# Kernel optimization log

Hardware: AMD Instinct MI355X
Metric: run time of the kernel (lower is better)

Reference implementation:

```python
"""Hybrid decoder trunk: DEPTH layers of a Griffin-style parallel-branch hybrid block.

Per layer (pre-RMSNorm everywhere, plain residual adds):
  x += 0.5 * SwiGLU_1(rms(x))                                   (macaron half-step FFN)
  u  = rms(x); P = u @ W_in   (one combined projection, columns partitioned among
       pool groups | RG-LRU input | RG-LRU gelu gate | FoX q,k,v | FoX forget logits | merge gates)
  A  = multi-scale causal pooling (windows 2,4,8,16 per channel group) - x, per-group linear, scale
  B  = causal depthwise conv(4) -> RG-LRU scan, times gelu gate
  C  = forgetting attention (softmax + cumulative log-forget bias), 128-query blocks
  x += (sig(gA)*A@Ua + sig(gB)*B@Ub + sig(gC)*C@Uc) @ W_o      (per-channel sigmoid merge)
  x += CrossAttn(rms(x), rms(mem))                              (4 heads into 256 memory tokens)
  x += 0.5 * SwiGLU_2(rms(x))
Final RMSNorm.

Inputs: x (BATCH, SEQ, D_MODEL) f32, mem (BATCH, 256, D_MODEL) f32, per-layer weights stacked on a
leading DEPTH axis. Output: (BATCH, SEQ, D_MODEL).
"""
import jax, jax.numpy as jnp
from jax import lax

D_MODEL = 1024
BATCH = 2
SEQ = 8192
DEPTH = 2

N_MEM = 256
POOL_WINDOWS = (2, 4, 8, 16)
POOL_GROUPS = 4
POOL_W = D_MODEL // 2
POOL_GW = POOL_W // POOL_GROUPS
LRU_W = D_MODEL
LRU_HEADS = 8
LRU_HD = LRU_W // LRU_HEADS
CONV_W = 4
LRU_C = 8.0
FOX_HEADS = 8
FOX_HD = 64
FOX_W = FOX_HEADS * FOX_HD
Q_BLOCK = 128
X_HEADS = 4
X_HD = D_MODEL // X_HEADS
D_FF = ((8 * D_MODEL // 3 + 127) // 128) * 128
N_BRANCH = 3
EPS = 1e-6
IN_SIZES = (POOL_W, LRU_W, LRU_W, FOX_W, FOX_W, FOX_W, FOX_HEADS, N_BRANCH * D_MODEL)
IN_W = sum(IN_SIZES)


def rmsnorm(x, g):
    xf = x.astype(jnp.float32)
    y = xf * lax.rsqrt(jnp.mean(xf * xf, axis=-1, keepdims=True) + EPS)
    return (y * g.astype(jnp.float32)).astype(x.dtype)


def swiglu(h, w_in, w_out):
    a, b = jnp.split(h @ w_in, 2, axis=-1)
    return (jax.nn.silu(a) * b) @ w_out


def pool_mixer(xa, w_grp, scale):
    B, S, _ = xa.shape
    xf = xa.astype(jnp.float32)
    cs = jnp.pad(jnp.cumsum(xf, axis=1), ((0, 0), (1, 0), (0, 0)))
    pos = jnp.arange(1, S + 1, dtype=jnp.float32)
    outs = []
    for g, w in enumerate(POOL_WINDOWS):
        c = cs[:, :, g * POOL_GW:(g + 1) * POOL_GW]
        lo = jnp.pad(c[:, :S + 1 - w], ((0, 0), (w - 1, 0), (0, 0)))
        cnt = jnp.minimum(pos, float(w))[None, :, None]
        outs.append((c[:, 1:] - lo) / cnt)
    mean = jnp.concatenate(outs, axis=-1)
    d = (mean - xf).astype(xa.dtype).reshape(B, S, POOL_GROUPS, POOL_GW)
    y = jnp.einsum('bsgc,gcd->bsgd', d, w_grp).reshape(B, S, POOL_W)
    return y * scale


def causal_depthwise_conv(x, w, b):
    S = x.shape[1]
    xp = jnp.pad(x, ((0, 0), (CONV_W - 1, 0), (0, 0)))
    y = b
    for k in range(CONV_W):
        y = y + xp[:, k:k + S] * w[k]
    return y


def rglru(xb, w_a, b_a, w_x, b_x, lam):
    B, S, _ = xb.shape
    xh = xb.reshape(B, S, LRU_HEADS, LRU_HD)
    r = jax.nn.sigmoid(jnp.einsum('bshc,hcd->bshd', xh, w_a).reshape(B, S, LRU_W) + b_a)
    i = jax.nn.sigmoid(jnp.einsum('bshc,hcd->bshd', xh, w_x).reshape(B, S, LRU_W) + b_x)
    log_a = -LRU_C * r.astype(jnp.float32) * jax.nn.softplus(-lam.astype(jnp.float32))
    a = jnp.exp(log_a)
    mult = jnp.sqrt(-jnp.expm1(2.0 * log_a))
    u = mult * (i * xb).astype(jnp.float32)

    def combine(l, rr):
        a1, b1 = l
        a2, b2 = rr
        return a1 * a2, a2 * b1 + b2

    _, h = lax.associative_scan(combine, (a, u), axis=1)
    return h.astype(xb.dtype)


def forgetting_attention(q, k, v, logf):
    B, S, _ = q.shape
    nb = S // Q_BLOCK
    q = q.reshape(B, S, FOX_HEADS, FOX_HD).transpose(0, 2, 1, 3)
    k = k.reshape(B, S, FOX_HEADS, FOX_HD).transpose(0, 2, 1, 3)
    v = v.reshape(B, S, FOX_HEADS, FOX_HD).transpose(0, 2, 1, 3)
    c = jnp.cumsum(logf.astype(jnp.float32), axis=1).transpose(0, 2, 1)
    qb = q.reshape(B, FOX_HEADS, nb, Q_BLOCK, FOX_HD).transpose(2, 0, 1, 3, 4)
    cb = c.reshape(B, FOX_HEADS, nb, Q_BLOCK).transpose(2, 0, 1, 3)
    starts = jnp.arange(nb, dtype=jnp.int32) * Q_BLOCK
    kpos = jnp.arange(S, dtype=jnp.int32)
    scale = FOX_HD ** -0.5

    def block(args):
        qi, ci, start = args
        s = jnp.einsum('bhqd,bhkd->bhqk', qi, k).astype(jnp.float32) * scale
        s = s + ci[..., None] - c[:, :, None, :]
        qpos = start + jnp.arange(Q_BLOCK, dtype=jnp.int32)
        s = jnp.where(kpos[None, :] <= qpos[:, None], s, -jnp.inf)
        p = jax.nn.softmax(s, axis=-1).astype(v.dtype)
        return jnp.einsum('bhqk,bhkd->bhqd', p, v)

    o = lax.map(block, (qb, cb, starts))
    return o.transpose(1, 0, 3, 2, 4).reshape(B, S, FOX_W)


def memory_cross_attention(h, m, w_q, w_kv, w_o):
    B, S, _ = h.shape
    q = (h @ w_q).reshape(B, S, X_HEADS, X_HD)
    k, v = jnp.split(m @ w_kv, 2, axis=-1)
    k = k.reshape(B, -1, X_HEADS, X_HD)
    v = v.reshape(B, -1, X_HEADS, X_HD)
    s = jnp.einsum('bshd,bmhd->bhsm', q, k).astype(jnp.float32) * (X_HD ** -0.5)
    p = jax.nn.softmax(s, axis=-1).astype(v.dtype)
    o = jnp.einsum('bhsm,bmhd->bshd', p, v).reshape(B, S, D_MODEL)
    return o @ w_o


def setup_inputs(seed: int = 0) -> dict:
    key = jax.random.key(seed)
    ks = iter(jax.random.split(key, 64))
    f32 = jnp.float32

    def dense(shape, fan_in):
        return jax.random.normal(next(ks), shape, f32) * (fan_in ** -0.5)

    def gain(shape):
        return 1.0 + 0.02 * jax.random.normal(next(ks), shape, f32)

    def bias(shape, s=0.01):
        return s * jax.random.normal(next(ks), shape, f32)

    L, D = DEPTH, D_MODEL
    a0 = jax.random.uniform(next(ks), (L, LRU_W), f32, 0.9, 0.999)
    s0 = a0 ** (1.0 / LRU_C)
    lru_lambda = jnp.log(s0) - jnp.log1p(-s0)
    return {
        "x": jax.random.normal(next(ks), (BATCH, SEQ, D), f32),
        "mem": jax.random.normal(next(ks), (BATCH, N_MEM, D), f32),
        "g_ffn1": gain((L, D)),
        "w_ffn1_in": dense((L, D, 2 * D_FF), D),
        "w_ffn1_out": dense((L, D_FF, D), D_FF),
        "g_mix": gain((L, D)),
        "w_in": dense((L, D, IN_W), D),
        "b_f": 2.0 + 0.5 * jax.random.normal(next(ks), (L, FOX_HEADS), f32),
        "b_gate": bias((L, N_BRANCH * D)),
        "w_pool": dense((L, POOL_GROUPS, POOL_GW, POOL_GW), POOL_GW),
        "pool_scale": gain((L, POOL_W)),
        "w_up_a": dense((L, POOL_W, D), POOL_W),
        "conv_w": dense((L, CONV_W, LRU_W), CONV_W),
        "conv_b": bias((L, LRU_W)),
        "w_rg_a": dense((L, LRU_HEADS, LRU_HD, LRU_HD), LRU_HD),
        "b_rg_a": bias((L, LRU_W)),
        "w_rg_x": dense((L, LRU_HEADS, LRU_HD, LRU_HD), LRU_HD),
        "b_rg_x": bias((L, LRU_W)),
        "lru_lambda": lru_lambda,
        "w_up_b": dense((L, LRU_W, D), LRU_W),
        "w_up_c": dense((L, FOX_W, D), FOX_W),
        "w_o": dense((L, D, D), D),
        "g_cross": gain((L, D)),
        "g_mem": gain((L, D)),
        "w_xq": dense((L, D, D), D),
        "w_xkv": dense((L, D, 2 * D), D),
        "w_xo": dense((L, D, D), D),
        "g_ffn2": gain((L, D)),
        "w_ffn2_in": dense((L, D, 2 * D_FF), D),
        "w_ffn2_out": dense((L, D_FF, D), D_FF),
        "g_final": gain((D,)),
    }


def reference(x, mem, g_ffn1, w_ffn1_in, w_ffn1_out, g_mix, w_in, b_f, b_gate, w_pool, pool_scale,
              w_up_a, conv_w, conv_b, w_rg_a, b_rg_a, w_rg_x, b_rg_x, lru_lambda, w_up_b, w_up_c, w_o,
              g_cross, g_mem, w_xq, w_xkv, w_xo, g_ffn2, w_ffn2_in, w_ffn2_out, g_final):
    B, S, D = x.shape
    offs = []
    acc = 0
    for n in IN_SIZES[:-1]:
        acc += n
        offs.append(acc)
    for l in range(DEPTH):
        x = x + 0.5 * swiglu(rmsnorm(x, g_ffn1[l]), w_ffn1_in[l], w_ffn1_out[l])
        u = rmsnorm(x, g_mix[l])
        xa, xb, gb, q, k, v, fl, gl = jnp.split(u @ w_in[l], offs, axis=-1)
        y_a = pool_mixer(xa, w_pool[l], pool_scale[l]) @ w_up_a[l]
        xb = causal_depthwise_conv(xb, conv_w[l], conv_b[l])
        h_b = rglru(xb, w_rg_a[l], b_rg_a[l], w_rg_x[l], b_rg_x[l], lru_lambda[l])
        y_b = (h_b * jax.nn.gelu(gb)) @ w_up_b[l]
        logf = jax.nn.log_sigmoid((fl + b_f[l]).astype(jnp.float32))
        y_c = forgetting_attention(q, k, v, logf) @ w_up_c[l]
        g = jax.nn.sigmoid(gl + b_gate[l]).reshape(B, S, N_BRANCH, D)
        merged = g[:, :, 0] * y_a + g[:, :, 1] * y_b + g[:, :, 2] * y_c
        x = x + merged @ w_o[l]
        x = x + memory_cross_attention(rmsnorm(x, g_cross[l]), rmsnorm(mem, g_mem[l]),
                                       w_xq[l], w_xkv[l], w_xo[l])
        x = x + 0.5 * swiglu(rmsnorm(x, g_ffn2[l]), w_ffn2_in[l], w_ffn2_out[l])
    return rmsnorm(x, g_final)
```

## Files before the change

### kernel.hip

```cpp
#include <hip/hip_runtime.h>
#include <hip/hip_cooperative_groups.h>
#include <cstdio>
#include <cstdint>
namespace cg = cooperative_groups;
namespace pg8 {
#define PG8_LAS __attribute__((address_space(3)))
typedef unsigned short bf16_t;
typedef short bf16x8 __attribute__((ext_vector_type(8)));
typedef float f32x4 __attribute__((ext_vector_type(4)));
typedef unsigned u32x4 __attribute__((ext_vector_type(4)));
constexpr int BM = 256, BK = 64, HALF = 128, HTB = HALF * BK * 2  , STAGE_BYTES = 8 * HTB, NXCD = 8, WGM = 8;

__host__ __device__ __forceinline__ int lds_byte(int r, int c) { const int st = (r >> 4) * 2 + (c >> 5), rr = r & 15, cc = c & 31, ob = rr * 64 + cc * 2; return st * 1024 + (ob ^ (((ob >> 9) & 1) << 5)); }
__host__ __device__ __forceinline__ void stage_rc(int b, int& R, int& C) { const int st = b / 1024, sb = b % 1024, swz = sb ^ (((sb >> 9) & 1) << 5); R = (st >> 1) * 16 + swz / 64; C = (st & 1) * 32 + (swz % 64) / 2; }
__host__ __device__ __forceinline__ int perm32(int rho) { const int n = rho >> 4, i = rho & 15; return 8 * (i >> 2) + 4 * n + (i & 3); }

struct Unit { int pm, pn; };
struct Gemm { const bf16_t* A; const bf16_t* Bt; int M, N, K, lda, ldb, a_pn_off; };

struct StaticOrder {
    int nM, nN, nwg, G, c;
    __host__ __device__ __forceinline__ void init(int M, int N, int G_, int c_) { nM = M / BM; nN = N / BM; nwg = nM * nN; G = G_; c = c_; }
    __host__ __device__ __forceinline__ bool next(int i, Unit& u) const {
        const long L = (long)i * G + c; if (L >= nwg) return false;
// ... 2 lines not shown
        u.pm = fm + ((wgid % nig) % gsz); u.pn = (wgid % nig) / gsz; return true;
    }
    __device__ __forceinline__ void a_ready(const Unit&) const {}
    __device__ __forceinline__ void done(const Unit&) const {}
};

__device__ __forceinline__ unsigned cvt_pk_bf16(float lo, float hi) { unsigned r; asm volatile("v_cvt_pk_bf16_f32 %0, %1, %2" : "=v"(r) : "v"(lo), "v"(hi)); return r; }
__device__ __forceinline__ float bperm(float v, int srclane) { return __int_as_float(__builtin_amdgcn_ds_bpermute(srclane << 2, __float_as_int(v))); }
typedef float f32x2 __attribute__((ext_vector_type(2)));
typedef unsigned u32x2 __attribute__((ext_vector_type(2)));
__device__ __forceinline__ float fsig(float v) { return __builtin_amdgcn_rcpf(1.f + __expf(-v)); }
__device__ __forceinline__ float fsilu(float v) { return v * fsig(v); }
__device__ __forceinline__ float fgelu_tanh(float v) { return v * fsig(1.5957691216057308f * (v + 0.044715f * v * v * v)); }
__device__ __forceinline__ float bf_lo(unsigned w) { return __uint_as_float(w << 16); }
__device__ __forceinline__ float bf_hi(unsigned w) { return __uint_as_float(w & 0xffff0000u); }
__device__ __forceinline__ float rstd_of(const float* ss, int row) { const f32x4* p = (const f32x4*)(ss + (size_t)row * 16); const f32x4 a = p[0], b = p[1], c = p[2], d = p[3];
    const float s = ((a[0] + a[1]) + (a[2] + a[3])) + ((b[0] + b[1]) + (b[2] + b[3])) + (((c[0] + c[1]) + (c[2] + c[3])) + ((d[0] + d[1]) + (d[2] + d[3]))); return rsqrtf(s * (1.0f / 1024.0f) + 1e-6f); }
__device__ __forceinline__ u32x4 pack8(const f32x4 v0, const f32x4 v1) { u32x4 w; w.x = cvt_pk_bf16(v0[0], v0[1]); w.y = cvt_pk_bf16(v0[2], v0[3]); w.z = cvt_pk_bf16(v1[0], v1[1]); w.w = cvt_pk_bf16(v1[2], v1[3]); return w; }

struct OneUnit { int pm, pn;
    __device__ __forceinline__ bool next(int i, Unit& u) const { if (i) return false; u.pm = pm; u.pn = pn; return true; }
    __device__ __forceinline__ void a_ready(const Unit&) const {}
    __device__ __forceinline__ void done(const Unit&) const {} };

struct EpiSwiglu { static constexpr bool PERM = true, AFTER_DRAIN = false; bf16_t* H; const float* ss; int ldh;
    __device__ __forceinline__ void operator()(const f32x4 (&acc)[2][2][4][2], const Unit& u, int wr, int wc, int fr, int fq) const {
        const int row0 = u.pm * BM + wr * 64 + fr, col0 = u.pn * HALF + wc * 32 + 8 * fq;
#pragma unroll
        for (int ai = 0; ai < 2; ++ai)
#pragma unroll
            for (int m = 0; m < 4; ++m) { const int row = row0 + ai * HALF + m * 16; const float rs = rstd_of(ss, row);
                f32x4 o0, o1;
#pragma unroll
                for (int i = 0; i < 4; ++i) { o0[i] = fsilu(acc[ai][0][m][0][i] * rs) * (acc[ai][1][m][0][i] * rs); o1[i] = fsilu(acc[ai][0][m][1][i] * rs) * (acc[ai][1][m][1][i] * rs); }
                *(u32x4*)(H + (size_t)row * ldh + col0) = pack8(o0, o1); __builtin_amdgcn_sched_barrier(0); }
    }
};
struct EpiResid { static constexpr bool PERM = false, AFTER_DRAIN = false; float* x; bf16_t* xb; float* ss; float scale;
    __device__ __forceinline__ void operator()(const f32x4 (&acc)[2][2][4][2], const Unit& u, int wr, int wc, int fr, int fq) const {
        float scl = scale; asm volatile("" : "+v"(scl)); const int row0 = u.pm * BM + wr * 64 + fr, col0 = u.pn * BM + wc * 32 + 4 * fq;
#pragma unroll
        for (int ai = 0; ai < 2; ++ai)
#pragma unroll
            for (int m = 0; m < 4; ++m) { const int row = row0 + ai * HALF + m * 16; float q = 0.f;
#pragma unroll
                for (int bj = 0; bj < 2; ++bj)
#pragma unroll
                    for (int n = 0; n < 2; ++n) { const size_t off = (size_t)row * 1024 + col0 + bj * HALF + n * 16;
                        f32x4 v = *(const f32x4*)(x + off) + acc[ai][bj][m][n] * scl; *(f32x4*)(x + off) = v;
                        u32x2 w; w.x = cvt_pk_bf16(v[0], v[1]); w.y = cvt_pk_bf16(v[2], v[3]); *(u32x2*)(xb + off) = w;
                        q += (v[0] * v[0] + v[1] * v[1]) + (v[2] * v[2] + v[3] * v[3]); }
                q += bperm(q, (fr + 16 * fq) ^ 16); q += bperm(q, (fr + 16 * fq) ^ 32);
                if (fq == 0) ss[(size_t)row * 16 + u.pn * 4 + wc] = q; }
    }
};
struct EpiRs { static constexpr bool PERM = true, AFTER_DRAIN = false; bf16_t* O; int ldc; const float* ss; float sc;
    __device__ __forceinline__ void operator()(const f32x4 (&acc)[2][2][4][2], const Unit& u, int wr, int wc, int fr, int fq) const {
        const int row0 = u.pm * BM + wr * 64 + fr, col0 = u.pn * BM + wc * 32 + 8 * fq;
#pragma unroll
        for (int ai = 0; ai < 2; ++ai)
#pragma unroll
            for (int m = 0; m < 4; ++m) { const int row = row0 + ai * HALF + m * 16; const float rs = (ss ? rstd_of(ss, row) : 1.f) * sc;
#pragma unroll
                for (int bj = 0; bj < 2; ++bj) *(u32x4*)(O + (size_t)row * ldc + col0 + bj * HALF) = pack8(acc[ai][bj][m][0] * rs, acc[ai][bj][m][1] * rs); }
    }
};
struct EpiWin { static constexpr bool PERM = true, AFTER_DRAIN = false; bf16_t *xa, *xl, *gg, *q, *k, *v; const float* ss; float qscale;
    __device__ __forceinline__ void operator()(const f32x4 (&acc)[2][2][4][2], const Unit& u, int wr, int wc, int fr, int fq) const {
        const int pn = u.pn; bf16_t* dst; int ld, ct; float sc = 1.f; bool act = false;
        if (pn < 2) { dst = xa; ld = 512; ct = pn; } else if (pn < 6) { dst = xl; ld = 1024; ct = pn - 2; } else if (pn < 10) { dst = gg; ld = 1024; ct = pn - 6; act = true; }
        else if (pn < 12) { dst = q; ld = 512; ct = pn - 10; sc = qscale; } else if (pn < 14) { dst = k; ld = 512; ct = pn - 12; } else { dst = v; ld = 512; ct = pn - 14; }
        const int row0 = u.pm * BM + wr * 64 + fr, col0 = ct * BM + wc * 32 + 8 * fq;
#pragma unroll
        for (int ai = 0; ai < 2; ++ai)
#pragma unroll
            for (int m = 0; m < 4; ++m) { const int row = row0 + ai * HALF + m * 16; const float rs = rstd_of(ss, row) * sc;
#pragma unroll
                for (int bj = 0; bj < 2; ++bj) { f32x4 v0 = acc[ai][bj][m][0] * rs, v1 = acc[ai][bj][m][1] * rs;
                    if (act) {
#pragma unroll
                        for (int i = 0; i < 4; ++i) { v0[i] = fgelu_tanh(v0[i]); v1[i] = fgelu_tanh(v1[i]); } }
                    *(u32x4*)(dst + (size_t)row * ld + col0 + bj * HALF) = pack8(v0, v1); __builtin_amdgcn_sched_barrier(0); } }
    }
};
struct EpiGate { static constexpr bool PERM = true, AFTER_DRAIN = false; bf16_t* stash; const float* bg; const float* ss;
    __device__ __forceinline__ void operator()(const f32x4 (&acc)[2][2][4][2], const Unit& u, int wr, int wc, int fr, int fq) const {
        const int row0 = u.pm * BM + wr * 64 + fr, col0 = u.pn * BM + wc * 32 + 8 * fq; int tid_o = threadIdx.x; asm volatile("" : "+v"(tid_o)); const int tid = tid_o;
        f32x4 bv[2][2];
#pragma unroll
        for (int bj = 0; bj < 2; ++bj)
#pragma unroll
            for (int n = 0; n < 2; ++n) bv[bj][n] = *(const f32x4*)(bg + col0 + bj * HALF + 4 * n);
#pragma unroll
        for (int ai = 0; ai < 2; ++ai)
#pragma unroll
            for (int m = 0; m < 4; ++m) { const int row = row0 + ai * HALF + m * 16; const float rs = rstd_of(ss, row);
#pragma unroll
                for (int bj = 0; bj < 2; ++bj) { f32x4 v0 = acc[ai][bj][m][0] * rs + bv[bj][0], v1 = acc[ai][bj][m][1] * rs + bv[bj][1];
#pragma unroll
                    for (int i = 0; i < 4; ++i) { v0[i] = fsig(v0[i]); v1[i] = fsig(v1[i]); }
                    *(u32x4*)(stash + ((size_t)((ai * 4 + m) * 2 + bj) * 512 + tid) * 8) = pack8(v0, v1); __builtin_amdgcn_sched_barrier(0); } }
    }
};
struct EpiMerge { static constexpr bool PERM = true, AFTER_DRAIN = false; const bf16_t* stash; bf16_t* mg; int first;
    __device__ __forceinline__ void operator()(const f32x4 (&acc)[2][2][4][2], const Unit& u, int wr, int wc, int fr, int fq) const {
        const int row0 = u.pm * BM + wr * 64 + fr, col0 = u.pn * BM + wc * 32 + 8 * fq; int tid_o = threadIdx.x; asm volatile("" : "+v"(tid_o)); const int tid = tid_o;
#pragma unroll
        for (int ai = 0; ai < 2; ++ai)
#pragma unroll
            for (int m = 0; m < 4; ++m) { const int row = row0 + ai * HALF + m * 16;
#pragma unroll
                for (int bj = 0; bj < 2; ++bj) { const u32x4 gw = *(const u32x4*)(stash + ((size_t)((ai * 4 + m) * 2 + bj) * 512 + tid) * 8);
                    bf16_t* p = mg + (size_t)row * 1024 + col0 + bj * HALF;
                    f32x4 v0 = acc[ai][bj][m][0], v1 = acc[ai][bj][m][1];
                    v0[0] *= bf_lo(gw.x); v0[1] *= bf_hi(gw.x); v0[2] *= bf_lo(gw.y); v0[3] *= bf_hi(gw.y); v1[0] *= bf_lo(gw.z); v1[1] *= bf_hi(gw.z); v1[2] *= bf_lo(gw.w); v1[3] *= bf_hi(gw.w);
                    if (!first) { const u32x4 ow = *(const u32x4*)p;
                        v0[0] += bf_lo(ow.x); v0[1] += bf_hi(ow.x); v0[2] += bf_lo(ow.y); v0[3] += bf_hi(ow.y); v1[0] += bf_lo(ow.z); v1[1] += bf_hi(ow.z); v1[2] += bf_lo(ow.w); v1[3] += bf_hi(ow.w); }
                    *(u32x4*)p = pack8(v0, v1); __builtin_amdgcn_sched_barrier(0); } }
    }
};
struct EpiKV { static constexpr bool PERM = true, AFTER_DRAIN = false; bf16_t* kx; bf16_t* vt;
    __device__ __forceinline__ void operator()(const f32x4 (&acc)[2][2][4][2], const Unit& u, int wr, int wc, int fr, int fq) const {
        if (u.pn < 4) { const int row0 = u.pm * BM + wr * 64 + fr, col0 = u.pn * BM + wc * 32 + 8 * fq;
#pragma unroll
            for (int ai = 0; ai < 2; ++ai)
#pragma unroll
                for (int m = 0; m < 4; ++m)
#pragma unroll
                    for (int bj = 0; bj < 2; ++bj) *(u32x4*)(kx + (size_t)(row0 + ai * HALF + m * 16) * 1024 + col0 + bj * HALF) = pack8(acc[ai][bj][m][0], acc[ai][bj][m][1]);
        } else { const int h = u.pn - 4, b = u.pm; bf16_t* base = vt + (size_t)(b * 4 + h) * 65536;
#pragma unroll
            for (int ai = 0; ai < 2; ++ai)
#pragma unroll
// ... 357 lines not shown
    { float* wfl = (float*)(ws + WS_WFL);
      for (int it = gw * 64 + lane; it < 8 * 1024; it += NGW * 64) { const int h = it >> 10, k = it & 1023; wfl[it] = gm[k] * win[(size_t)k * INW + 4096 + h]; } }
    { const float* mem = tab_in(TB, 1); bf16* mn = (bf16*)(ws + WS_MEMN);
      for (int r = gw; r < 512; r += NGW) { const f32x4* xr = (const f32x4*)(mem + (size_t)r * D) + lane; f32x4 v[4]; float s = 0.f;
#pragma unroll
          for (int j = 0; j < 4; ++j) { v[j] = xr[64 * j]; s += (v[j].x * v[j].x + v[j].y * v[j].y) + (v[j].z * v[j].z + v[j].w * v[j].w); }
          const float rs = rsqrtf(wave_sum(s, lane) * (1.f / D) + 1e-6f); unsigned long long* o8 = (unsigned long long*)(mn + (size_t)r * D) + lane;
#pragma unroll
          for (int j = 0; j < 4; ++j) { const f32x4 gv = *((const f32x4*)gmem + lane + 64 * j);
              o8[64 * j] = (unsigned long long)pk2(v[j].x * rs * gv.x, v[j].y * rs * gv.y) | ((unsigned long long)pk2(v[j].z * rs * gv.z, v[j].w * rs * gv.w) << 32); } } }
    if (l == 0) {
        const float* x = tab_in(TB, 0); float* xo = xout; bf16* xb = (bf16*)(ws + WS_XB); float* ss = (float*)(ws + WS_SSP);
        for (int r = gw; r < M; r += NGW) { const f32x4* xr = (const f32x4*)(x + (size_t)r * D) + lane; f32x4* orow = (f32x4*)(xo + (size_t)r * D) + lane; f32x4 v[4]; float s = 0.f;
#pragma unroll
            for (int j = 0; j < 4; ++j) { v[j] = xr[64 * j]; orow[64 * j] = v[j]; s += (v[j].x * v[j].x + v[j].y * v[j].y) + (v[j].z * v[j].z + v[j].w * v[j].w); }
            s = wave_sum(s, lane); if (lane < 16) ss[(size_t)r * 16 + lane] = lane == 0 ? s : 0.f; unsigned long long* o8 = (unsigned long long*)(xb + (size_t)r * D) + lane;
#pragma unroll
            for (int j = 0; j < 4; ++j) o8[64 * j] = (unsigned long long)pk2(v[j].x, v[j].y) | ((unsigned long long)pk2(v[j].z, v[j].w) << 32); }
    }
}
#undef g1
#undef w1i
#undef w1o
#undef gm
#undef win
#undef wpool
#undef psc
#undef wua
#undef wra
#undef wrx
#undef wub
// ... 107 lines not shown
    __syncthreads();
    const int hh = wid >> 2, s = wid & 3, chl = 128 * hh + 32 * s + r32, ch = ch0 + chl, head = 2 * hp + hh;
    const float bav = ba[ch], bxv = bx[ch]; const float nl = -lam[ch]; const float sp8 = 8.f * (fmaxf(nl, 0.f) + flog1p(__expf(-fabsf(nl))));
    bf16x8 fa[8], fx[8];
#pragma unroll
    for (int ks = 0; ks < 8; ++ks) { fa[ks] = *(const bf16x8*)(WaT + (size_t)head * 16384 + (32 * s + r32) * 128 + 16 * ks + 8 * hi); fx[ks] = *(const bf16x8*)(WxT + (size_t)head * 16384 + (32 * s + r32) * 128 + 16 * ks + 8 * hi); }
    float hrun = FINAL ? h0s[chl] : 0.f, Arun = 1.f;
    for (int mb = 0; mb < 4; ++mb) {
        f32x16 accA = {0.f, 0.f, 0.f, 0.f, 0.f, 0.f, 0.f, 0.f, 0.f, 0.f, 0.f, 0.f, 0.f, 0.f, 0.f, 0.f}, accX = accA;
#pragma unroll
        for (int ks = 0; ks < 8; ++ks) { const bf16x8 af = *(const LAS bf16x8*)(xc + (32 * mb + r32) * XP + 128 * hh + 16 * ks + 8 * hi);
            accA = __builtin_amdgcn_mfma_f32_32x32x16_bf16(af, fa[ks], accA, 0, 0, 0); accX = __builtin_amdgcn_mfma_f32_32x32x16_bf16(af, fx[ks], accX, 0, 0, 0); }
        float a[16], u[16];
#pragma unroll
        for (int r = 0; r < 16; ++r) { const int tok = 32 * mb + crow16(r, hi); const float xcv = bf2f(xc[tok * XP + chl]);
            const float rg = pg8::fsig(accA[r] + bav), la = -rg * sp8, av = __expf(la), mult = sqrtf(fmaxf(1.f - __expf(2.f * la), 0.f)), ig = pg8::fsig(accX[r] + bxv);
            a[r] = av; u[r] = mult * ig * xcv; }
        float As[4], Hs[4], Ap[4], Hp[4], hin[4];
#pragma unroll
        for (int g = 0; g < 4; ++g) { float Aq = 1.f, Hq = 0.f;
#pragma unroll
            for (int i = 0; i < 4; ++i) { Hq = a[4 * g + i] * Hq + u[4 * g + i]; Aq *= a[4 * g + i]; }
            As[g] = Aq; Hs[g] = Hq; Ap[g] = bperm(Aq, lane ^ 32); Hp[g] = bperm(Hq, lane ^ 32); }
#pragma unroll
        for (int g = 0; g < 4; ++g) { const float A0 = hi ? Ap[g] : As[g], H0 = hi ? Hp[g] : Hs[g], A1 = hi ? As[g] : Ap[g], H1 = hi ? Hs[g] : Hp[g];
            const float hA = hrun, hB = A0 * hA + H0; hrun = A1 * hB + H1; Arun *= A0 * A1; hin[g] = hi ? hB : hA; }
        if (FINAL) {
#pragma unroll
            for (int g = 0; g < 4; ++g) { float hc = hin[g];
#pragma unroll
                for (int i = 0; i < 4; ++i) { const int r = 4 * g + i; hc = a[r] * hc + u[r]; bf16* p = gg + (m0 + 32 * mb + crow16(r, hi)) * 1024 + ch; *p = (bf16)f2bf(hc * bf2f(*p)); } }
// ... 140 lines not shown
        for (int i = 0; i < 31; ++i) TB[i] = (unsigned long long)args.in[i];
    }
    if (tid == 1) { TB[40] = 0ull; }
    __syncthreads();
    (void)xcd_barrier_post((unsigned*)(args.ws + WS_BAR), (volatile LAS unsigned*)(lds + TAB_OFF + 320));
    grid.sync();
    unsigned char* ws = args.ws;
    float* X = args.out;
    float* SS = (float*)(ws + WS_SSP);
    bf16* XB = (bf16*)(ws + WS_XB);
    bf16* HB = (bf16*)(ws + WS_H);
    constexpr float C2X = 0.0625f * 1.4426950408889634f;
#define GSYNC() do { asm volatile("s_waitcnt vmcnt(0) lgkmcnt(0)" ::: "memory"); { XcdBarrier xb_; xb_.bar = (unsigned*)(ws + WS_BAR); xb_.x = xb_xcc_id(); xb_.st = (volatile LAS unsigned*)(lds + TAB_OFF + 320); xcd_barrier(xb_); } tid = threadIdx.x; asm volatile("" : "+v"(tid)); lane = tid & 63; wave = __builtin_amdgcn_readfirstlane(tid >> 6); G = gridDim.x; bx = blockIdx.x; asm volatile("" : "+s"(G), "+s"(bx)); vcu = (G % 8 == 0) ? (bx % 8) * (G / 8) + bx / 8 : bx; gw = vcu * NWAVES + wave; NGW = G * NWAVES; { unsigned long long wsi_ = (unsigned long long)ws; asm volatile("" : "+s"(wsi_)); ws = (unsigned char*)(GAS unsigned char*)wsi_; } } while (0)

    for (int l = 0; l < DEPTH; ++l) {
        float* ss0 = SS + (size_t)(4 * l + 0) * M * 16; float* ss1 = SS + (size_t)(4 * l + 1) * M * 16; float* ss2 = SS + (size_t)(4 * l + 2) * M * 16; float* ss3 = SS + (size_t)(4 * l + 3) * M * 16; float* ss4 = SS + (size_t)(4 * l + 4) * M * 16;
        phase_prologue(TB, ws, X, l, lds, gw, NGW, lane, wave);
        GSYNC();
        { pg8::Gemm g{XB, (const bf16*)(ws + WS_W1IN), M, 2 * DFF, D, D, D, 0}; pg8::StaticOrder S; S.init(M, 2 * DFF, G, bx);
          pg8::EpiSwiglu E{HB, ss0, DFF};
          pg8::gemm_phase<pg8::EpiSwiglu, pg8::StaticOrder, true, true>(lds, g, S, E); }
        if (bx >= G / 2) { pg8::Gemm g{(const bf16*)(ws + WS_MEMN), (const bf16*)(ws + WS_WXKV), 512, 2 * D, D, D, D, 0}; pg8::StaticOrder S; S.init(512, 2 * D, G, bx - G / 2);
          pg8::EpiKV E{(bf16*)(ws + WS_KX), (bf16*)(ws + WS_VT)};
          pg8::gemm_phase<pg8::EpiKV, pg8::StaticOrder, true, true>(lds, g, S, E); }
        GSYNC();
        { pg8::Gemm g{HB, (const bf16*)(ws + WS_W1OUT), M, D, DFF, DFF, DFF, 0}; pg8::StaticOrder S; S.init(M, D, G, bx);
          pg8::EpiResid E{X, XB, ss1, 0.5f};
          pg8::gemm_phase<pg8::EpiResid, pg8::StaticOrder, true, true>(lds, g, S, E); }
        GSYNC();
        { pg8::Gemm g{XB, (const bf16*)(ws + WS_WIN), M, 4096, D, D, D, 0}; pg8::StaticOrder S; S.init(M, 4096, G, bx);
          pg8::EpiWin E{(bf16*)(ws + WS_XA), (bf16*)(ws + WS_XL), (bf16*)(ws + WS_GG), (bf16*)(ws + WS_Q), (bf16*)(ws + WS_K), (bf16*)(ws + WS_V), ss1, FOX_C2};
          pg8::gemm_phase<pg8::EpiWin, pg8::StaticOrder, true, true>(lds, g, S, E); }
        phase_fl(XB, (const float*)(ws + WS_WFL), tab_in(TB, 7) + l * 8, ss1, (float*)(ws + WS_LOGF), gw, NGW, lane);
        GSYNC();
        if (vcu < 16) cumsum_bh((const float*)(ws + WS_LOGF), (float*)(ws + WS_CTIL), vcu, (LAS float*)lds);
        for (int it = vcu; it < 512; it += G)
            lru_item<false>(lds, it >> 8, (it >> 6) & 3, it & 63, (const bf16*)(ws + WS_XL), (bf16*)(ws + WS_GG), tab_in(TB, 12) + (size_t)l * 4 * D, tab_in(TB, 13) + l * D, (const bf16*)(ws + WS_WAT), (const bf16*)(ws + WS_WXT),
                            tab_in(TB, 15) + l * D, tab_in(TB, 17) + l * D, tab_in(TB, 18) + l * D, (float*)(ws + WS_SUMM));
        phase_pool((const bf16*)(ws + WS_XA), (bf16*)(ws + WS_YA), vcu * NTHR + tid, G * NTHR);
        phase_kmax((const bf16*)(ws + WS_K), (float*)(ws + WS_KPART), gw, NGW, lane);
        GSYNC();
        for (int it = vcu; it < 512; it += G)
            lru_item<true>(lds, it >> 8, (it >> 6) & 3, it & 63, (const bf16*)(ws + WS_XL), (bf16*)(ws + WS_GG), tab_in(TB, 12) + (size_t)l * 4 * D, tab_in(TB, 13) + l * D, (const bf16*)(ws + WS_WAT), (const bf16*)(ws + WS_WXT),
// ... 6 lines not shown
          bf16* stash = (bf16*)(ws + WS_STASH) + (size_t)bx * 65536; bf16* mg = (bf16*)(ws + WS_MG);
          for (int i = 0; S.next(i, u); ++i) { const pg8::OneUnit O1{u.pm, u.pn};
#pragma unroll 1
              for (int br = 0; br < 3; ++br) {
                  { pg8::Gemm g{XB, (const bf16*)(ws + WS_WG) + (size_t)br * D * D, M, D, D, D, D, 0}; pg8::EpiGate E{stash, tab_in(TB, 8) + (size_t)l * 3 * D + br * D, ss1};
                    pg8::gemm_phase<pg8::EpiGate, pg8::OneUnit, true, true>(lds, g, O1, E); }
                  asm volatile("s_waitcnt vmcnt(0)" ::: "memory"); __builtin_amdgcn_fence(__ATOMIC_ACQUIRE, "agent"); __syncthreads();
                  const bf16* Ab = br == 0 ? (const bf16*)(ws + WS_YA) : br == 1 ? (const bf16*)(ws + WS_GG) : (const bf16*)(ws + WS_YC);
                  const bf16* Ub = br == 0 ? (const bf16*)(ws + WS_UA) : br == 1 ? (const bf16*)(ws + WS_UB) : (const bf16*)(ws + WS_UC);
                  const int Kb = br == 1 ? 1024 : 512;
                  { pg8::Gemm g{Ab, Ub, M, D, Kb, Kb, Kb, 0}; pg8::EpiMerge E{stash, mg, br == 0 ? 1 : 0};
                    pg8::gemm_phase<pg8::EpiMerge, pg8::OneUnit, true, true>(lds, g, O1, E); }
                  asm volatile("s_waitcnt vmcnt(0)" ::: "memory"); __builtin_amdgcn_fence(__ATOMIC_ACQUIRE, "agent"); __syncthreads();
              } } }
        GSYNC();
        { pg8::Gemm g{(const bf16*)(ws + WS_MG), (const bf16*)(ws + WS_WO), M, D, D, D, D, 0}; pg8::StaticOrder S; S.init(M, D, G, bx);
          pg8::EpiResid E{X, XB, ss2, 1.0f};
          pg8::gemm_phase<pg8::EpiResid, pg8::StaticOrder, true, true>(lds, g, S, E); }
        GSYNC();
        { pg8::Gemm g{XB, (const bf16*)(ws + WS_WXQ), M, D, D, D, D, 0}; pg8::StaticOrder S; S.init(M, D, G, bx);
          pg8::EpiRs E{(bf16*)(ws + WS_QX), D, ss2, C2X};
          pg8::gemm_phase<pg8::EpiRs, pg8::StaticOrder, true, true>(lds, g, S, E); }
        GSYNC();
        { bf16* pb = (bf16*)(ws + WS_PBUF) + (size_t)bx * 65536; const pg8::OneUnit O1{0, 0};
          for (int uid = vcu; uid < 256; uid += G) { const int rt = uid >> 2, h = uid & 3, b = rt >> 5;
              int KX = 256; asm volatile("" : "+s"(KX));
              bf16* qo = (bf16*)(ws + WS_QX) + (size_t)rt * 256 * D + h * 256;
              { pg8::Gemm g{qo, (const bf16*)(ws + WS_KX) + (size_t)b * 256 * D + h * 256, 256, 256, KX, D, D, 0}; pg8::EpiSoftmaxP E{pb};
                pg8::gemm_phase<pg8::EpiSoftmaxP, pg8::OneUnit, false, true>(lds, g, O1, E); }
              asm volatile("s_waitcnt vmcnt(0)" ::: "memory"); __builtin_amdgcn_fence(__ATOMIC_ACQUIRE, "agent"); __syncthreads();
              { pg8::Gemm g{pb, (const bf16*)(ws + WS_VT) + (size_t)(b * 4 + h) * 65536, 256, 256, KX, 256, 256, 0}; pg8::EpiRs E{qo, D, nullptr, 1.0f};
                pg8::gemm_phase<pg8::EpiRs, pg8::OneUnit, true, true>(lds, g, O1, E); }
              asm volatile("s_waitcnt vmcnt(0)" ::: "memory"); __syncthreads();
          } }
        GSYNC();
        { pg8::Gemm g{(const bf16*)(ws + WS_QX), (const bf16*)(ws + WS_WXO), M, D, D, D, D, 0}; pg8::StaticOrder S; S.init(M, D, G, bx);
          pg8::EpiResid E{X, XB, ss3, 1.0f};
          pg8::gemm_phase<pg8::EpiResid, pg8::StaticOrder, true, true>(lds, g, S, E); }
        GSYNC();
        { pg8::Gemm g{XB, (const bf16*)(ws + WS_W2IN), M, 2 * DFF, D, D, D, 0}; pg8::StaticOrder S; S.init(M, 2 * DFF, G, bx);
          pg8::EpiSwiglu E{HB, ss3, DFF};
          pg8::gemm_phase<pg8::EpiSwiglu, pg8::StaticOrder, true, true>(lds, g, S, E); }
        GSYNC();
        { pg8::Gemm g{HB, (const bf16*)(ws + WS_W2OUT), M, D, DFF, DFF, DFF, 0}; pg8::StaticOrder S; S.init(M, D, G, bx);
          pg8::EpiResid E{X, XB, ss4, 0.5f};
          pg8::gemm_phase<pg8::EpiResid, pg8::StaticOrder, true, true>(lds, g, S, E); }
        GSYNC();
    }
    phase_final(X, tab_in(TB, 30), gw, NGW, lane);
#undef GSYNC
}

extern "C" void kernel_launch(void* const* d_in, const int* in_sizes, int n_in, void* d_out, int out_size, void* d_ws, size_t ws_size, hipStream_t stream) {
    static int grid = 0;
    if (grid == 0) {
        if (n_in != 31 || out_size != M * D || ws_size < WS_END) { fprintf(stderr, "kernel_launch: unexpected problem (n_in %d, out %d, ws %zu)\n", n_in, out_size, ws_size); grid = -1; return; }
        int dev = 0, cus = 0, per_cu = 0;
        (void)hipGetDevice(&dev); (void)hipDeviceGetAttribute(&cus, hipDeviceAttributeMultiprocessorCount, dev);
        if (hipFuncSetAttribute((const void*)hybrid_fwd, hipFuncAttributeMaxDynamicSharedMemorySize, LDS_BYTES) != hipSuccess) { fprintf(stderr, "kernel_launch: hipFuncSetAttribute failed\n"); grid = -1; return; }
        if (hipOccupancyMaxActiveBlocksPerMultiprocessor(&per_cu, (const void*)hybrid_fwd, NTHR, LDS_BYTES) != hipSuccess || per_cu < 1) per_cu = 1;
        (void)hipGetLastError();
// ... 13 lines not shown
```

Baseline: 3.204 ms.

## Fuse cross-attention Q projection into attention loop and compact row sum-of-squares

Drops the separate cross-attention Q-projection GEMM phase and its grid barrier. Each attention work unit now computes its own 256x256 Q tile into a per-block scratch buffer before the QK softmax. Row sum-of-squares partials shrink from 16 to 4 floats per row, reduced through LDS in a new after-drain residual epilogue, and norm factors are batch-loaded up front. The merge epilogue batches its loads, and RG-LRU reuses exp(la) squared instead of a second exp. The trade-off is that Q projection work is now redone per head-tile, residual GEMMs run unit-by-unit without the pipelined scheduler, and WS_Q is reused as scratch.

After: 3.137 ms. 1.02x faster.

```diff
diff --git a/kernel.hip b/kernel.hip
--- a/kernel.hip
+++ b/kernel.hip
@@ -40,9 +40,21 @@
 __device__ __forceinline__ float fgelu_tanh(float v) { return v * fsig(1.5957691216057308f * (v + 0.044715f * v * v * v)); }
 __device__ __forceinline__ float bf_lo(unsigned w) { return __uint_as_float(w << 16); }
 __device__ __forceinline__ float bf_hi(unsigned w) { return __uint_as_float(w & 0xffff0000u); }
-__device__ __forceinline__ float rstd_of(const float* ss, int row) { const f32x4* p = (const f32x4*)(ss + (size_t)row * 16); const f32x4 a = p[0], b = p[1], c = p[2], d = p[3];
-    const float s = ((a[0] + a[1]) + (a[2] + a[3])) + ((b[0] + b[1]) + (b[2] + b[3])) + (((c[0] + c[1]) + (c[2] + c[3])) + ((d[0] + d[1]) + (d[2] + d[3]))); return rsqrtf(s * (1.0f / 1024.0f) + 1e-6f); }
+__device__ __forceinline__ float rstd_of(const float* ss, int row) { const f32x4 a = *(const f32x4*)(ss + (size_t)row * 4); return rsqrtf(((a[0] + a[1]) + (a[2] + a[3])) * (1.0f / 1024.0f) + 1e-6f); }
 __device__ __forceinline__ u32x4 pack8(const f32x4 v0, const f32x4 v1) { u32x4 w; w.x = cvt_pk_bf16(v0[0], v0[1]); w.y = cvt_pk_bf16(v0[2], v0[3]); w.z = cvt_pk_bf16(v1[0], v1[1]); w.w = cvt_pk_bf16(v1[2], v1[3]); return w; }
+
+__device__ __forceinline__ void rstd8(const float* ss, int row0, float sc, float (&rs)[2][4]) {
+    f32x4 pa[2][4];
+#pragma unroll
+    for (int ai = 0; ai < 2; ++ai)
+#pragma unroll
+        for (int m = 0; m < 4; ++m) pa[ai][m] = *(const f32x4*)(ss + (size_t)(row0 + ai * HALF + m * 16) * 4);
+#pragma unroll
+    for (int ai = 0; ai < 2; ++ai)
+#pragma unroll
+        for (int m = 0; m < 4; ++m) { const f32x4 a = pa[ai][m]; rs[ai][m] = rsqrtf(((a[0] + a[1]) + (a[2] + a[3])) * (1.0f / 1024.0f) + 1e-6f) * sc; }
+    __builtin_amdgcn_sched_barrier(0);
+}
 
 struct OneUnit { int pm, pn;
     __device__ __forceinline__ bool next(int i, Unit& u) const { if (i) return false; u.pm = pm; u.pn = pn; return true; }
@@ -51,20 +63,21 @@
 
 struct EpiSwiglu { static constexpr bool PERM = true, AFTER_DRAIN = false; bf16_t* H; const float* ss; int ldh;
     __device__ __forceinline__ void operator()(const f32x4 (&acc)[2][2][4][2], const Unit& u, int wr, int wc, int fr, int fq) const {
-        const int row0 = u.pm * BM + wr * 64 + fr, col0 = u.pn * HALF + wc * 32 + 8 * fq;
+        const int row0 = u.pm * BM + wr * 64 + fr, col0 = u.pn * HALF + wc * 32 + 8 * fq; float rsv[2][4]; rstd8(ss, row0, 1.f, rsv);
 #pragma unroll
         for (int ai = 0; ai < 2; ++ai)
 #pragma unroll
-            for (int m = 0; m < 4; ++m) { const int row = row0 + ai * HALF + m * 16; const float rs = rstd_of(ss, row);
+            for (int m = 0; m < 4; ++m) { const int row = row0 + ai * HALF + m * 16; const float rs = rsv[ai][m];
                 f32x4 o0, o1;
 #pragma unroll
                 for (int i = 0; i < 4; ++i) { o0[i] = fsilu(acc[ai][0][m][0][i] * rs) * (acc[ai][1][m][0][i] * rs); o1[i] = fsilu(acc[ai][0][m][1][i] * rs) * (acc[ai][1][m][1][i] * rs); }
                 *(u32x4*)(H + (size_t)row * ldh + col0) = pack8(o0, o1); __builtin_amdgcn_sched_barrier(0); }
     }
 };
-struct EpiResid { static constexpr bool PERM = false, AFTER_DRAIN = false; float* x; bf16_t* xb; float* ss; float scale;
-    __device__ __forceinline__ void operator()(const f32x4 (&acc)[2][2][4][2], const Unit& u, int wr, int wc, int fr, int fq) const {
+struct EpiResid { static constexpr bool PERM = false, AFTER_DRAIN = true; float* x; bf16_t* xb; float* ss; float scale;
+    __device__ __forceinline__ void fused(f32x4 (&acc)[2][2][4][2], const Unit& u, int wr, int wc, int fr, int fq, PG8_LAS unsigned char* lds, int wid, int lane) const {
         float scl = scale; asm volatile("" : "+v"(scl)); const int row0 = u.pm * BM + wr * 64 + fr, col0 = u.pn * BM + wc * 32 + 4 * fq;
+        PG8_LAS float* P = (PG8_LAS float*)lds;
 #pragma unroll
         for (int ai = 0; ai < 2; ++ai)
 #pragma unroll
@@ -77,16 +90,25 @@
                         u32x2 w; w.x = cvt_pk_bf16(v[0], v[1]); w.y = cvt_pk_bf16(v[2], v[3]); *(u32x2*)(xb + off) = w;
                         q += (v[0] * v[0] + v[1] * v[1]) + (v[2] * v[2] + v[3] * v[3]); }
                 q += bperm(q, (fr + 16 * fq) ^ 16); q += bperm(q, (fr + 16 * fq) ^ 32);
-                if (fq == 0) ss[(size_t)row * 16 + u.pn * 4 + wc] = q; }
+                if (fq == 0) P[(ai * HALF + wr * 64 + m * 16 + fr) * 4 + wc] = q; }
+        asm volatile("s_waitcnt lgkmcnt(0)" ::: "memory"); __builtin_amdgcn_s_barrier(); asm volatile("" ::: "memory");
+        const int tl = wid * 64 + lane;
+        if (tl < 256) { const f32x4 a = *(const PG8_LAS f32x4*)(P + tl * 4); ss[(size_t)(u.pm * BM + tl) * 4 + u.pn] = (a[0] + a[1]) + (a[2] + a[3]); }
+        asm volatile("s_waitcnt lgkmcnt(0)" ::: "memory"); __builtin_amdgcn_s_barrier(); asm volatile("" ::: "memory");
     }
 };
 struct EpiRs { static constexpr bool PERM = true, AFTER_DRAIN = false; bf16_t* O; int ldc; const float* ss; float sc;
     __device__ __forceinline__ void operator()(const f32x4 (&acc)[2][2][4][2], const Unit& u, int wr, int wc, int fr, int fq) const {
-        const int row0 = u.pm * BM + wr * 64 + fr, col0 = u.pn * BM + wc * 32 + 8 * fq;
+        const int row0 = u.pm * BM + wr * 64 + fr, col0 = u.pn * BM + wc * 32 + 8 * fq; float rsv[2][4];
+        if (ss) rstd8(ss, row0, sc, rsv); else {
+#pragma unroll
+            for (int a = 0; a < 2; ++a)
+#pragma unroll
+                for (int b = 0; b < 4; ++b) rsv[a][b] = sc; }
 #pragma unroll
         for (int ai = 0; ai < 2; ++ai)
 #pragma unroll
-            for (int m = 0; m < 4; ++m) { const int row = row0 + ai * HALF + m * 16; const float rs = (ss ? rstd_of(ss, row) : 1.f) * sc;
+            for (int m = 0; m < 4; ++m) { const int row = row0 + ai * HALF + m * 16; const float rs = rsv[ai][m];
 #pragma unroll
                 for (int bj = 0; bj < 2; ++bj) *(u32x4*)(O + (size_t)row * ldc + col0 + bj * HALF) = pack8(acc[ai][bj][m][0] * rs, acc[ai][bj][m][1] * rs); }
     }
@@ -96,11 +118,11 @@
         const int pn = u.pn; bf16_t* dst; int ld, ct; float sc = 1.f; bool act = false;
         if (pn < 2) { dst = xa; ld = 512; ct = pn; } else if (pn < 6) { dst = xl; ld = 1024; ct = pn - 2; } else if (pn < 10) { dst = gg; ld = 1024; ct = pn - 6; act = true; }
         else if (pn < 12) { dst = q; ld = 512; ct = pn - 10; sc = qscale; } else if (pn < 14) { dst = k; ld = 512; ct = pn - 12; } else { dst = v; ld = 512; ct = pn - 14; }
-        const int row0 = u.pm * BM + wr * 64 + fr, col0 = ct * BM + wc * 32 + 8 * fq;
+        const int row0 = u.pm * BM + wr * 64 + fr, col0 = ct * BM + wc * 32 + 8 * fq; float rsv[2][4]; rstd8(ss, row0, sc, rsv);
 #pragma unroll
         for (int ai = 0; ai < 2; ++ai)
 #pragma unroll
-            for (int m = 0; m < 4; ++m) { const int row = row0 + ai * HALF + m * 16; const float rs = rstd_of(ss, row) * sc;
+            for (int m = 0; m < 4; ++m) { const int row = row0 + ai * HALF + m * 16; const float rs = rsv[ai][m];
 #pragma unroll
                 for (int bj = 0; bj < 2; ++bj) { f32x4 v0 = acc[ai][bj][m][0] * rs, v1 = acc[ai][bj][m][1] * rs;
                     if (act) {
@@ -117,10 +139,11 @@
         for (int bj = 0; bj < 2; ++bj)
 #pragma unroll
             for (int n = 0; n < 2; ++n) bv[bj][n] = *(const f32x4*)(bg + col0 + bj * HALF + 4 * n);
+        float rsv[2][4]; rstd8(ss, row0, 1.f, rsv);
 #pragma unroll
         for (int ai = 0; ai < 2; ++ai)
 #pragma unroll
-            for (int m = 0; m < 4; ++m) { const int row = row0 + ai * HALF + m * 16; const float rs = rstd_of(ss, row);
+            for (int m = 0; m < 4; ++m) { const float rs = rsv[ai][m];
 #pragma unroll
                 for (int bj = 0; bj < 2; ++bj) { f32x4 v0 = acc[ai][bj][m][0] * rs + bv[bj][0], v1 = acc[ai][bj][m][1] * rs + bv[bj][1];
 #pragma unroll
@@ -132,17 +155,21 @@
     __device__ __forceinline__ void operator()(const f32x4 (&acc)[2][2][4][2], const Unit& u, int wr, int wc, int fr, int fq) const {
         const int row0 = u.pm * BM + wr * 64 + fr, col0 = u.pn * BM + wc * 32 + 8 * fq; int tid_o = threadIdx.x; asm volatile("" : "+v"(tid_o)); const int tid = tid_o;
 #pragma unroll
-        for (int ai = 0; ai < 2; ++ai)
-#pragma unroll
-            for (int m = 0; m < 4; ++m) { const int row = row0 + ai * HALF + m * 16;
-#pragma unroll
-                for (int bj = 0; bj < 2; ++bj) { const u32x4 gw = *(const u32x4*)(stash + ((size_t)((ai * 4 + m) * 2 + bj) * 512 + tid) * 8);
-                    bf16_t* p = mg + (size_t)row * 1024 + col0 + bj * HALF;
-                    f32x4 v0 = acc[ai][bj][m][0], v1 = acc[ai][bj][m][1];
-                    v0[0] *= bf_lo(gw.x); v0[1] *= bf_hi(gw.x); v0[2] *= bf_lo(gw.y); v0[3] *= bf_hi(gw.y); v1[0] *= bf_lo(gw.z); v1[1] *= bf_hi(gw.z); v1[2] *= bf_lo(gw.w); v1[3] *= bf_hi(gw.w);
-                    if (!first) { const u32x4 ow = *(const u32x4*)p;
-                        v0[0] += bf_lo(ow.x); v0[1] += bf_hi(ow.x); v0[2] += bf_lo(ow.y); v0[3] += bf_hi(ow.y); v1[0] += bf_lo(ow.z); v1[1] += bf_hi(ow.z); v1[2] += bf_lo(ow.w); v1[3] += bf_hi(ow.w); }
-                    *(u32x4*)p = pack8(v0, v1); __builtin_amdgcn_sched_barrier(0); } }
+        for (int ai = 0; ai < 2; ++ai) { u32x4 gw[4][2], ow[4][2];
+#pragma unroll
+            for (int m = 0; m < 4; ++m)
+#pragma unroll
+                for (int bj = 0; bj < 2; ++bj) { gw[m][bj] = *(const u32x4*)(stash + ((size_t)((ai * 4 + m) * 2 + bj) * 512 + tid) * 8);
+                    ow[m][bj] = first ? (u32x4){0u, 0u, 0u, 0u} : *(const u32x4*)(mg + (size_t)(row0 + ai * HALF + m * 16) * 1024 + col0 + bj * HALF); }
+            __builtin_amdgcn_sched_barrier(0);
+#pragma unroll
+            for (int m = 0; m < 4; ++m)
+#pragma unroll
+                for (int bj = 0; bj < 2; ++bj) { const u32x4 g = gw[m][bj], o = ow[m][bj]; f32x4 v0 = acc[ai][bj][m][0], v1 = acc[ai][bj][m][1];
+                    v0[0] = v0[0] * bf_lo(g.x) + bf_lo(o.x); v0[1] = v0[1] * bf_hi(g.x) + bf_hi(o.x); v0[2] = v0[2] * bf_lo(g.y) + bf_lo(o.y); v0[3] = v0[3] * bf_hi(g.y) + bf_hi(o.y);
+                    v1[0] = v1[0] * bf_lo(g.z) + bf_lo(o.z); v1[1] = v1[1] * bf_hi(g.z) + bf_hi(o.z); v1[2] = v1[2] * bf_lo(g.w) + bf_lo(o.w); v1[3] = v1[3] * bf_hi(g.w) + bf_hi(o.w);
+                    *(u32x4*)(mg + (size_t)(row0 + ai * HALF + m * 16) * 1024 + col0 + bj * HALF) = pack8(v0, v1); }
+            __builtin_amdgcn_sched_barrier(0); }
     }
 };
 struct EpiKV { static constexpr bool PERM = true, AFTER_DRAIN = false; bf16_t* kx; bf16_t* vt;
@@ -530,7 +557,7 @@
         for (int r = gw; r < M; r += NGW) { const f32x4* xr = (const f32x4*)(x + (size_t)r * D) + lane; f32x4* orow = (f32x4*)(xo + (size_t)r * D) + lane; f32x4 v[4]; float s = 0.f;
 #pragma unroll
             for (int j = 0; j < 4; ++j) { v[j] = xr[64 * j]; orow[64 * j] = v[j]; s += (v[j].x * v[j].x + v[j].y * v[j].y) + (v[j].z * v[j].z + v[j].w * v[j].w); }
-            s = wave_sum(s, lane); if (lane < 16) ss[(size_t)r * 16 + lane] = lane == 0 ? s : 0.f; unsigned long long* o8 = (unsigned long long*)(xb + (size_t)r * D) + lane;
+            s = wave_sum(s, lane); if (lane < 4) ss[(size_t)r * 4 + lane] = lane == 0 ? s : 0.f; unsigned long long* o8 = (unsigned long long*)(xb + (size_t)r * D) + lane;
 #pragma unroll
             for (int j = 0; j < 4; ++j) o8[64 * j] = (unsigned long long)pk2(v[j].x, v[j].y) | ((unsigned long long)pk2(v[j].z, v[j].w) << 32); }
     }
@@ -668,7 +695,7 @@
         float a[16], u[16];
 #pragma unroll
         for (int r = 0; r < 16; ++r) { const int tok = 32 * mb + crow16(r, hi); const float xcv = bf2f(xc[tok * XP + chl]);
-            const float rg = pg8::fsig(accA[r] + bav), la = -rg * sp8, av = __expf(la), mult = sqrtf(fmaxf(1.f - __expf(2.f * la), 0.f)), ig = pg8::fsig(accX[r] + bxv);
+            const float rg = pg8::fsig(accA[r] + bav), la = -rg * sp8, av = __expf(la), mult = sqrtf(fmaxf(1.f - av * av, 0.f)), ig = pg8::fsig(accX[r] + bxv);
             a[r] = av; u[r] = mult * ig * xcv; }
         float As[4], Hs[4], Ap[4], Hp[4], hin[4];
 #pragma unroll
@@ -839,7 +866,7 @@
 #define GSYNC() do { asm volatile("s_waitcnt vmcnt(0) lgkmcnt(0)" ::: "memory"); { XcdBarrier xb_; xb_.bar = (unsigned*)(ws + WS_BAR); xb_.x = xb_xcc_id(); xb_.st = (volatile LAS unsigned*)(lds + TAB_OFF + 320); xcd_barrier(xb_); } tid = threadIdx.x; asm volatile("" : "+v"(tid)); lane = tid & 63; wave = __builtin_amdgcn_readfirstlane(tid >> 6); G = gridDim.x; bx = blockIdx.x; asm volatile("" : "+s"(G), "+s"(bx)); vcu = (G % 8 == 0) ? (bx % 8) * (G / 8) + bx / 8 : bx; gw = vcu * NWAVES + wave; NGW = G * NWAVES; { unsigned long long wsi_ = (unsigned long long)ws; asm volatile("" : "+s"(wsi_)); ws = (unsigned char*)(GAS unsigned char*)wsi_; } } while (0)
 
     for (int l = 0; l < DEPTH; ++l) {
-        float* ss0 = SS + (size_t)(4 * l + 0) * M * 16; float* ss1 = SS + (size_t)(4 * l + 1) * M * 16; float* ss2 = SS + (size_t)(4 * l + 2) * M * 16; float* ss3 = SS + (size_t)(4 * l + 3) * M * 16; float* ss4 = SS + (size_t)(4 * l + 4) * M * 16;
+        float* ss0 = SS + (size_t)(4 * l + 0) * M * 4; float* ss1 = SS + (size_t)(4 * l + 1) * M * 4; float* ss2 = SS + (size_t)(4 * l + 2) * M * 4; float* ss3 = SS + (size_t)(4 * l + 3) * M * 4; float* ss4 = SS + (size_t)(4 * l + 4) * M * 4;
         phase_prologue(TB, ws, X, l, lds, gw, NGW, lane, wave);
         GSYNC();
         { pg8::Gemm g{XB, (const bf16*)(ws + WS_W1IN), M, 2 * DFF, D, D, D, 0}; pg8::StaticOrder S; S.init(M, 2 * DFF, G, bx);
@@ -849,9 +876,9 @@
           pg8::EpiKV E{(bf16*)(ws + WS_KX), (bf16*)(ws + WS_VT)};
           pg8::gemm_phase<pg8::EpiKV, pg8::StaticOrder, true, true>(lds, g, S, E); }
         GSYNC();
-        { pg8::Gemm g{HB, (const bf16*)(ws + WS_W1OUT), M, D, DFF, DFF, DFF, 0}; pg8::StaticOrder S; S.init(M, D, G, bx);
+        { pg8::Gemm g{HB, (const bf16*)(ws + WS_W1OUT), M, D, DFF, DFF, DFF, 0}; pg8::StaticOrder S; S.init(M, D, G, bx); pg8::Unit u_;
           pg8::EpiResid E{X, XB, ss1, 0.5f};
-          pg8::gemm_phase<pg8::EpiResid, pg8::StaticOrder, true, true>(lds, g, S, E); }
+          for (int i_ = 0; S.next(i_, u_); ++i_) { const pg8::OneUnit O1{u_.pm, u_.pn}; pg8::gemm_phase<pg8::EpiResid, pg8::OneUnit, false, true>(lds, g, O1, E); } }
         GSYNC();
         { pg8::Gemm g{XB, (const bf16*)(ws + WS_WIN), M, 4096, D, D, D, 0}; pg8::StaticOrder S; S.init(M, 4096, G, bx);
           pg8::EpiWin E{(bf16*)(ws + WS_XA), (bf16*)(ws + WS_XL), (bf16*)(ws + WS_GG), (bf16*)(ws + WS_Q), (bf16*)(ws + WS_K), (bf16*)(ws + WS_V), ss1, FOX_C2};
@@ -888,19 +915,18 @@
                   asm volatile("s_waitcnt vmcnt(0)" ::: "memory"); __builtin_amdgcn_fence(__ATOMIC_ACQUIRE, "agent"); __syncthreads();
               } } }
         GSYNC();
-        { pg8::Gemm g{(const bf16*)(ws + WS_MG), (const bf16*)(ws + WS_WO), M, D, D, D, D, 0}; pg8::StaticOrder S; S.init(M, D, G, bx);
+        { pg8::Gemm g{(const bf16*)(ws + WS_MG), (const bf16*)(ws + WS_WO), M, D, D, D, D, 0}; pg8::StaticOrder S; S.init(M, D, G, bx); pg8::Unit u_;
           pg8::EpiResid E{X, XB, ss2, 1.0f};
-          pg8::gemm_phase<pg8::EpiResid, pg8::StaticOrder, true, true>(lds, g, S, E); }
-        GSYNC();
-        { pg8::Gemm g{XB, (const bf16*)(ws + WS_WXQ), M, D, D, D, D, 0}; pg8::StaticOrder S; S.init(M, D, G, bx);
-          pg8::EpiRs E{(bf16*)(ws + WS_QX), D, ss2, C2X};
-          pg8::gemm_phase<pg8::EpiRs, pg8::StaticOrder, true, true>(lds, g, S, E); }
+          for (int i_ = 0; S.next(i_, u_); ++i_) { const pg8::OneUnit O1{u_.pm, u_.pn}; pg8::gemm_phase<pg8::EpiResid, pg8::OneUnit, false, true>(lds, g, O1, E); } }
         GSYNC();
         { bf16* pb = (bf16*)(ws + WS_PBUF) + (size_t)bx * 65536; const pg8::OneUnit O1{0, 0};
           for (int uid = vcu; uid < 256; uid += G) { const int rt = uid >> 2, h = uid & 3, b = rt >> 5;
               int KX = 256; asm volatile("" : "+s"(KX));
-              bf16* qo = (bf16*)(ws + WS_QX) + (size_t)rt * 256 * D + h * 256;
-              { pg8::Gemm g{qo, (const bf16*)(ws + WS_KX) + (size_t)b * 256 * D + h * 256, 256, 256, KX, D, D, 0}; pg8::EpiSoftmaxP E{pb};
+              bf16* qo = (bf16*)(ws + WS_QX) + (size_t)rt * 256 * D + h * 256; bf16* qs = (bf16*)(ws + WS_Q) + (size_t)bx * 65536;
+              { pg8::Gemm g{XB + (size_t)rt * 256 * D, (const bf16*)(ws + WS_WXQ) + (size_t)h * 256 * D, 256, 256, D, D, D, 0}; pg8::EpiRs E{qs, 256, ss2 + (size_t)rt * 256 * 4, C2X};
+                pg8::gemm_phase<pg8::EpiRs, pg8::OneUnit, true, true>(lds, g, O1, E); }
+              asm volatile("s_waitcnt vmcnt(0)" ::: "memory"); __builtin_amdgcn_fence(__ATOMIC_ACQUIRE, "agent"); __syncthreads();
+              { pg8::Gemm g{qs, (const bf16*)(ws + WS_KX) + (size_t)b * 256 * D + h * 256, 256, 256, KX, 256, D, 0}; pg8::EpiSoftmaxP E{pb};
                 pg8::gemm_phase<pg8::EpiSoftmaxP, pg8::OneUnit, false, true>(lds, g, O1, E); }
               asm volatile("s_waitcnt vmcnt(0)" ::: "memory"); __builtin_amdgcn_fence(__ATOMIC_ACQUIRE, "agent"); __syncthreads();
               { pg8::Gemm g{pb, (const bf16*)(ws + WS_VT) + (size_t)(b * 4 + h) * 65536, 256, 256, KX, 256, 256, 0}; pg8::EpiRs E{qo, D, nullptr, 1.0f};
@@ -908,17 +934,17 @@
               asm volatile("s_waitcnt vmcnt(0)" ::: "memory"); __syncthreads();
           } }
         GSYNC();
-        { pg8::Gemm g{(const bf16*)(ws + WS_QX), (const bf16*)(ws + WS_WXO), M, D, D, D, D, 0}; pg8::StaticOrder S; S.init(M, D, G, bx);
+        { pg8::Gemm g{(const bf16*)(ws + WS_QX), (const bf16*)(ws + WS_WXO), M, D, D, D, D, 0}; pg8::StaticOrder S; S.init(M, D, G, bx); pg8::Unit u_;
           pg8::EpiResid E{X, XB, ss3, 1.0f};
-          pg8::gemm_phase<pg8::EpiResid, pg8::StaticOrder, true, true>(lds, g, S, E); }
+          for (int i_ = 0; S.next(i_, u_); ++i_) { const pg8::OneUnit O1{u_.pm, u_.pn}; pg8::gemm_phase<pg8::EpiResid, pg8::OneUnit, false, true>(lds, g, O1, E); } }
         GSYNC();
         { pg8::Gemm g{XB, (const bf16*)(ws + WS_W2IN), M, 2 * DFF, D, D, D, 0}; pg8::StaticOrder S; S.init(M, 2 * DFF, G, bx);
           pg8::EpiSwiglu E{HB, ss3, DFF};
           pg8::gemm_phase<pg8::EpiSwiglu, pg8::StaticOrder, true, true>(lds, g, S, E); }
         GSYNC();
-        { pg8::Gemm g{HB, (const bf16*)(ws + WS_W2OUT), M, D, DFF, DFF, DFF, 0}; pg8::StaticOrder S; S.init(M, D, G, bx);
+        { pg8::Gemm g{HB, (const bf16*)(ws + WS_W2OUT), M, D, DFF, DFF, DFF, 0}; pg8::StaticOrder S; S.init(M, D, G, bx); pg8::Unit u_;
           pg8::EpiResid E{X, XB, ss4, 0.5f};
-          pg8::gemm_phase<pg8::EpiResid, pg8::StaticOrder, true, true>(lds, g, S, E); }
+          for (int i_ = 0; S.next(i_, u_); ++i_) { const pg8::OneUnit O1{u_.pm, u_.pn}; pg8::gemm_phase<pg8::EpiResid, pg8::OneUnit, false, true>(lds, g, O1, E); } }
         GSYNC();
     }
     phase_final(X, tab_in(TB, 30), gw, NGW, lane);
```
